# Optimization experiments

Measured on AMD Instinct MI355X. Metric: run time of the kernel, lower is better.

## Reference

```python
import math
import jax, jax.numpy as jnp
from jax import lax

D_MODEL = 1024
BATCH = 8
SEQ = 2048
DEPTH = 2
DEC_BATCH = 32
DEC_SEQ = 1
PAST_LEN = 16384

GROUP_W = D_MODEL // 4
N_PROJ = 9 * GROUP_W
CONV_A_WIDTH = 31
HEAD_DIM = 64
N_HEADS_B = GROUP_W // HEAD_DIM
DIL_CONFIGS = ((128, 1), (512, 4), (2048, 16))
MAX_WINDOW = max(w for w, _ in DIL_CONFIGS)
Q_BLOCK = 128
ATTN_SCALE = 1.0 / math.sqrt(HEAD_DIM)
CONV_C_WIDTH = 3
POOL_WINDOWS = (2, 4, 8, 16)
POOL_GROUP = GROUP_W // len(POOL_WINDOWS)
POOL_STATE = max(POOL_WINDOWS) - 1
FF_DIM = -(-8 * D_MODEL // (3 * 256)) * 256
EPS = 1e-6
NEG = -1e30


def rmsnorm(x, g):
    xf = x.astype(jnp.float32)
    y = xf * lax.rsqrt(jnp.mean(xf * xf, axis=-1, keepdims=True) + EPS)
    return (y * g.astype(jnp.float32)).astype(x.dtype)


def layernorm(x, g, b):
    xf = x.astype(jnp.float32)
    mu = jnp.mean(xf, axis=-1, keepdims=True)
    xc = xf - mu
    y = xc * lax.rsqrt(jnp.mean(xc * xc, axis=-1, keepdims=True) + EPS)
    return (y * g.astype(jnp.float32) + b.astype(jnp.float32)).astype(x.dtype)


def depthwise_causal_conv(xp, w):
    c = xp.shape[-1]
    return lax.conv_general_dilated(xp, w[:, None, :].astype(xp.dtype), window_strides=(1,), padding="VALID",
                                    dimension_numbers=("NWC", "WIO", "NWC"), feature_group_count=c)


def multi_pool(up, pos0):
    n, tot, c = up.shape
    t = tot - POOL_STATE
    uf = up.astype(jnp.float32)
    cs = jnp.concatenate([jnp.zeros((n, 1, c), jnp.float32), jnp.cumsum(uf, axis=1)], axis=1)
    pos = pos0 + jnp.arange(t)
    p1 = POOL_STATE + 1
    outs = []
    for g, w in enumerate(POOL_WINDOWS):
        sl = slice(g * POOL_GROUP, (g + 1) * POOL_GROUP)
        s = cs[:, p1:p1 + t, sl] - cs[:, p1 - w:p1 - w + t, sl]
        cnt = jnp.minimum(w, pos + 1).astype(jnp.float32)[None, :, None]
        outs.append(s / cnt)
    return (jnp.concatenate(outs, axis=-1) - uf[:, POOL_STATE:]).astype(up.dtype)


def band_attn(q, k, v, n_back):
    n, l, h, hd = q.shape
    nb = -(-l // Q_BLOCK)
    lp = nb * Q_BLOCK
    qb = jnp.pad(q, [(0, 0), (0, lp - l), (0, 0), (0, 0)]).reshape(n, nb, Q_BLOCK, h, hd)

    def windows(a):
        ab = jnp.pad(a, [(0, 0), (Q_BLOCK, lp - l), (0, 0), (0, 0)]).reshape(n, nb + 1, Q_BLOCK, h, hd)
        return jnp.concatenate([ab[:, :-1], ab[:, 1:]], axis=2)

    kw, vw = windows(k), windows(v)
    s = jnp.einsum("nbqhd,nbkhd->nbhqk", qb.astype(jnp.float32), kw.astype(jnp.float32)) * ATTN_SCALE
    qi = jnp.arange(Q_BLOCK)[:, None]
    ki = jnp.arange(2 * Q_BLOCK)[None, :] - Q_BLOCK
    rel = qi - ki
    kpos = jnp.arange(nb)[:, None, None] * Q_BLOCK + ki[None]
    mask = (rel >= 0)[None] & (rel <= n_back)[None] & (kpos >= 0)
    s = jnp.where(mask[None, :, None], s, NEG)
    m = jnp.max(s, axis=-1, keepdims=True)
    p = jnp.exp(s - m)
    den = jnp.sum(p, axis=-1)
    o = jnp.einsum("nbhqk,nbkhd->nbqhd", p, vw.astype(jnp.float32))
    den_t = jnp.moveaxis(den, 2, 3)
    lse_t = jnp.moveaxis(m[..., 0] + jnp.log(den), 2, 3)
    o = o / den_t[..., None]
    return o.reshape(n, lp, h, hd)[:, :l], lse_t.reshape(n, lp, h)[:, :l]


def combine_by_denominator(outs, lses):
    w = jax.nn.softmax(jnp.stack(lses, axis=0), axis=0)
    return jnp.einsum("cnth,cnthd->nthd", w, jnp.stack(outs, axis=0))


def dilated_attn_prompt(q, k, v):
    n, s, h, hd = q.shape
    outs, lses = [], []
    for window, dil in DIL_CONFIGS:
        l = s // dil

        def to_sub(a):
            return a.reshape(n, l, dil, h, hd).transpose(0, 2, 1, 3, 4).reshape(n * dil, l, h, hd)

        o, lse = band_attn(to_sub(q), to_sub(k), to_sub(v), window // dil)
        outs.append(o.reshape(n, dil, l, h, hd).transpose(0, 2, 1, 3, 4).reshape(n, s, h, hd))
        lses.append(lse.reshape(n, dil, l, h).transpose(0, 2, 1, 3).reshape(n, s, h))
    return combine_by_denominator(outs, lses)


def dilated_attn_sample(q, kc, vc, buf_len):
    t = q.shape[1]
    qf = q.astype(jnp.float32)
    outs, lses = [], []
    for window, dil in DIL_CONFIGS:
        nk = window // dil + 1
        idx = buf_len + jnp.arange(t)[:, None] - jnp.arange(nk)[None, :] * dil
        valid = idx >= 0
        idc = jnp.maximum(idx, 0)
        kg = jnp.take(kc, idc, axis=1).astype(jnp.float32)
        vg = jnp.take(vc, idc, axis=1).astype(jnp.float32)
        s = jnp.einsum("nthd,ntkhd->nthk", qf, kg) * ATTN_SCALE
        s = jnp.where(valid[None, :, None, :], s, NEG)
        m = jnp.max(s, axis=-1, keepdims=True)
        p = jnp.exp(s - m)
        den = jnp.sum(p, axis=-1)
        o = jnp.einsum("nthk,ntkhd->nthd", p, vg) / den[..., None]
        outs.append(o)
        lses.append(m[..., 0] + jnp.log(den))
    return combine_by_denominator(outs, lses)


def hybrid_mixer(h, pos0, kbuf, vbuf, abuf, cbuf, pbuf, w_in, conv_a_w, conv_a_b, ln_a_g, ln_a_b,
                 conv_c_w, pool_w, pool_scale, w_out):
    n, t, _ = h.shape
    proj = h @ w_in
    a_val, a_gate, q, k, v, c_x, c_b, c_c, d_u = jnp.split(proj, 9, axis=-1)
    ga = a_val * jax.nn.sigmoid(a_gate)
    ap = jnp.concatenate([abuf, ga], axis=1)
    ya = depthwise_causal_conv(ap, conv_a_w) + conv_a_b
    ya = jax.nn.silu(layernorm(ya, ln_a_g, ln_a_b))
    new_a = ap[:, -(CONV_A_WIDTH - 1):]
    q = q.reshape(n, t, N_HEADS_B, HEAD_DIM)
    k = k.reshape(n, t, N_HEADS_B, HEAD_DIM)
    v = v.reshape(n, t, N_HEADS_B, HEAD_DIM)
    if kbuf is None:
        ob = dilated_attn_prompt(q, k, v)
        keep = min(MAX_WINDOW, t)
        new_k, new_v = k[:, t - keep:], v[:, t - keep:]
    else:
        buf_len = kbuf.shape[1]
        kc = jnp.concatenate([kbuf, k], axis=1)
        vc = jnp.concatenate([vbuf, v], axis=1)
        ob = dilated_attn_sample(q, kc, vc, buf_len)
        new_k, new_v = kc[:, -buf_len:], vc[:, -buf_len:]
    ob = ob.reshape(n, t, GROUP_W).astype(h.dtype)
    cp = jnp.concatenate([cbuf, c_c * c_x], axis=1)
    yc = c_b * depthwise_causal_conv(cp, conv_c_w)
    new_c = cp[:, -(CONV_C_WIDTH - 1):]
    pp = jnp.concatenate([pbuf, d_u], axis=1)
    yd = multi_pool(pp, pos0).reshape(n, t, len(POOL_WINDOWS), POOL_GROUP)
    yd = jnp.einsum("ntgc,gce->ntge", yd, pool_w).reshape(n, t, GROUP_W) * pool_scale
    new_p = pp[:, -POOL_STATE:]
    mix = jnp.concatenate([ya, ob, yc, yd], axis=-1) @ w_out
    return mix, (new_k, new_v, new_a, new_c, new_p)


def swiglu(h, w_gu, w_down):
    g, u = jnp.split(h @ w_gu, 2, axis=-1)
    return (jax.nn.silu(g) * u) @ w_down


def trunk(x, pos0, caches, w_in, conv_a_w, conv_a_b, ln_a_g, ln_a_b, conv_c_w, pool_w, pool_scale,
          w_out, norm1_g, norm2_g, w_gu, w_down, final_g):
    n = x.shape[0]
    new = ([], [], [], [], [])
    for l in range(DEPTH):
        if caches is None:
            kb = vb = None
            ab = jnp.zeros((n, CONV_A_WIDTH - 1, GROUP_W), x.dtype)
            cb = jnp.zeros((n, CONV_C_WIDTH - 1, GROUP_W), x.dtype)
            pb = jnp.zeros((n, POOL_STATE, GROUP_W), x.dtype)
        else:
            kb, vb, ab, cb, pb = caches[0][l], caches[1][l], caches[2][l], caches[3][l], caches[4][l]
        h = rmsnorm(x, norm1_g[l])
        mix, st = hybrid_mixer(h, pos0, kb, vb, ab, cb, pb, w_in[l], conv_a_w[l], conv_a_b[l], ln_a_g[l],
                               ln_a_b[l], conv_c_w[l], pool_w[l], pool_scale[l], w_out[l])
        x = x + mix
        x = x + swiglu(rmsnorm(x, norm2_g[l]), w_gu[l], w_down[l])
        for lst, s in zip(new, st):
            lst.append(s)
    y = rmsnorm(x, final_g)
    return y, [jnp.stack(s, axis=0) for s in new]


def setup_inputs(seed: int = 0) -> dict:
    key = jax.random.key(seed)
    ks = jax.random.split(key, 24)
    f32 = jnp.float32
    buf_s = min(MAX_WINDOW, PAST_LEN)
    nrm = lambda k, shape, sc: jax.random.normal(k, shape, f32) * sc
    return {
        "x_prompt": nrm(ks[0], (BATCH, SEQ, D_MODEL), 1.0),
        "x_sample": nrm(ks[1], (DEC_BATCH, DEC_SEQ, D_MODEL), 1.0),
        "cache_win_k": nrm(ks[2], (DEPTH, DEC_BATCH, buf_s, N_HEADS_B, HEAD_DIM), 1.0),
        "cache_win_v": nrm(ks[3], (DEPTH, DEC_BATCH, buf_s, N_HEADS_B, HEAD_DIM), 1.0),
        "state_conv_a": nrm(ks[4], (DEPTH, DEC_BATCH, CONV_A_WIDTH - 1, GROUP_W), 0.5),
        "state_conv_c": nrm(ks[5], (DEPTH, DEC_BATCH, CONV_C_WIDTH - 1, GROUP_W), 1.0),
        "state_pool": nrm(ks[6], (DEPTH, DEC_BATCH, POOL_STATE, GROUP_W), 1.0),
        "w_in": nrm(ks[7], (DEPTH, D_MODEL, N_PROJ), D_MODEL ** -0.5),
        "conv_a_w": nrm(ks[8], (DEPTH, CONV_A_WIDTH, GROUP_W), CONV_A_WIDTH ** -0.5),
        "conv_a_b": nrm(ks[9], (DEPTH, GROUP_W), 0.02),
        "ln_a_g": 1.0 + nrm(ks[10], (DEPTH, GROUP_W), 0.02),
        "ln_a_b": nrm(ks[11], (DEPTH, GROUP_W), 0.02),
        "conv_c_w": nrm(ks[12], (DEPTH, CONV_C_WIDTH, GROUP_W), CONV_C_WIDTH ** -0.5),
        "pool_w": nrm(ks[13], (DEPTH, len(POOL_WINDOWS), POOL_GROUP, POOL_GROUP), POOL_GROUP ** -0.5),
        "pool_scale": 1.0 + nrm(ks[14], (DEPTH, GROUP_W), 0.02),
        "w_out": nrm(ks[15], (DEPTH, D_MODEL, D_MODEL), D_MODEL ** -0.5),
        "norm1_g": 1.0 + nrm(ks[16], (DEPTH, D_MODEL), 0.02),
        "norm2_g": 1.0 + nrm(ks[17], (DEPTH, D_MODEL), 0.02),
        "w_gu": nrm(ks[18], (DEPTH, D_MODEL, 2 * FF_DIM), D_MODEL ** -0.5),
        "w_down": nrm(ks[19], (DEPTH, FF_DIM, D_MODEL), FF_DIM ** -0.5),
        "final_g": 1.0 + nrm(ks[20], (D_MODEL,), 0.02),
    }


def reference(x_prompt, x_sample, cache_win_k, cache_win_v, state_conv_a, state_conv_c, state_pool,
              w_in, conv_a_w, conv_a_b, ln_a_g, ln_a_b, conv_c_w, pool_w, pool_scale, w_out,
              norm1_g, norm2_g, w_gu, w_down, final_g):
    y_prompt, st_p = trunk(x_prompt, 0, None, w_in, conv_a_w, conv_a_b, ln_a_g, ln_a_b, conv_c_w, pool_w,
                           pool_scale, w_out, norm1_g, norm2_g, w_gu, w_down, final_g)
    caches = (cache_win_k, cache_win_v, state_conv_a, state_conv_c, state_pool)
    y_sample, st_s = trunk(x_sample, PAST_LEN, caches, w_in, conv_a_w, conv_a_b, ln_a_g, ln_a_b, conv_c_w,
                           pool_w, pool_scale, w_out, norm1_g, norm2_g, w_gu, w_down, final_g)
    k_p, v_p, a_p, c_p, p_p = st_p
    k_s, v_s, a_s, c_s, p_s = st_s
    return (y_prompt, y_sample, k_p, v_p, a_p, c_p, p_p, k_s, v_s, a_s, c_s, p_s)
```

## Files before the change

kernel.hip:

```cpp
#include <hip/hip_runtime.h>
#include <cstdio>
#include <cstdint>

constexpr int DM = 1024, NPROJ = 2304, FFD = 2816, NGU = 5632, GW = 256;
constexpr int NB = 8, SEQ = 2048, MP = NB * SEQ, MS = 32, MPAD = 16640, DEPTH = 2, BUF = 2048;
constexpr float EPSN = 1e-6f;
constexpr int C_AV = 0, C_AG = 256, C_Q = 512, C_K = 768, C_V = 1024, C_CX = 1280, C_CB = 1536, C_CC = 1792, C_DU = 2048;
constexpr size_t O_Y = 0, O_YS = 16777216, O_KP = 16809984, O_VP = 25198592, O_AP = 33587200, O_CP = 33710080, O_PP = 33718272,
                 O_KS = 33779712, O_VS = 67334144, O_AS = 100888576, O_CS = 101380096, O_PS = 101412864, O_END = 101658624;
namespace pg8 {
#define PG8_LAS __attribute__((address_space(3)))
typedef unsigned short bf16_t;
typedef short bf16x8 __attribute__((ext_vector_type(8)));
typedef float f32x4 __attribute__((ext_vector_type(4)));
typedef unsigned u32x4 __attribute__((ext_vector_type(4)));
constexpr int BM = 256, BK = 64, HALF = 128, HTB = HALF * BK * 2  , STAGE_BYTES = 8 * HTB, NXCD = 8, WGM = 8;

__host__ __device__ __forceinline__ int lds_byte(int r, int c) { const int st = (r >> 4) * 2 + (c >> 5), rr = r & 15, cc = c & 31, ob = rr * 64 + cc * 2; return st * 1024 + (ob ^ (((ob >> 9) & 1) << 5)); }
__host__ __device__ __forceinline__ void stage_rc(int b, int& R, int& C) { const int st = b / 1024, sb = b % 1024, swz = sb ^ (((sb >> 9) & 1) << 5); R = (st >> 1) * 16 + swz / 64; C = (st & 1) * 32 + (swz % 64) / 2; }
__host__ __device__ __forceinline__ int perm32(int rho) { const int n = rho >> 4, i = rho & 15; return 8 * (i >> 2) + 4 * n + (i & 3); }

struct Unit { int pm, pn; };
struct Gemm { const bf16_t* A; const bf16_t* Bt; int M, N, K; };

struct StaticOrder {
    int nM, nN, nwg, G, c;
    __host__ __device__ void init(int M, int N, int G_, int c_) { nM = M / BM; nN = N / BM; nwg = nM * nN; G = G_; c = c_; }
    __host__ __device__ bool next(int i, Unit& u) const {
        const long L = (long)i * G + c; if (L >= nwg) return false;
        int wgid = (int)L; { const int q = nwg / NXCD, r = nwg % NXCD, xcd = wgid % NXCD, off = wgid / NXCD; wgid = (xcd < r ? xcd * (q + 1) : r * (q + 1) + (xcd - r) * q) + off; }
        const int nig = WGM * nN, gid = wgid / nig, fm = gid * WGM, gsz = (nM - fm) < WGM ? (nM - fm) : WGM;
        u.pm = fm + ((wgid % nig) % gsz); u.pn = (wgid % nig) / gsz; return true;
    }
    __device__ __forceinline__ void a_ready(const Unit&) const {}
    __device__ __forceinline__ void done(const Unit&) const {}
};
__device__ __forceinline__ unsigned cvt_pk_bf16(float lo, float hi) { unsigned r; asm volatile("v_cvt_pk_bf16_f32 %0, %1, %2" : "=v"(r) : "v"(lo), "v"(hi)); return r; }
typedef float f32x2 __attribute__((ext_vector_type(2)));
__device__ __forceinline__ float row_rs(const float* part, int row, int fq) {
    const f32x4 p = *(const f32x4*)(part + (size_t)row * 16 + 4 * fq);
    float s = (p[0] + p[1]) + (p[2] + p[3]);
    s += __shfl_xor(s, 16); s += __shfl_xor(s, 32);
    return __builtin_amdgcn_rsqf(s * (1.0f / 1024.0f) + 1e-6f);
}
struct EpiProj {
    static constexpr bool PERM = true, AFTER_DRAIN = false;
    bf16_t* proj; const float* part; float* kp; float* vp; float* ks; float* vs; int mp, ldp;
    __device__ __forceinline__ void operator()(const f32x4 (&acc)[2][2][4][2], const Unit& u, int wr, int wc, int fr, int fq) const {
        const int row0 = u.pm * BM + wr * 64 + fr, cw = wc * 32 + 8 * fq;
        const bool iskv = (u.pn == 3) || (u.pn == 4);
        float* kvp = (u.pn == 3) ? kp : vp; float* kvs = (u.pn == 3) ? ks : vs;
#pragma unroll
        for (int ai = 0; ai < 2; ++ai)
#pragma unroll
            for (int m = 0; m < 4; ++m) {
                const int row = row0 + ai * HALF + m * 16;
                const float r = row_rs(part, row, fq);
                bf16_t* rowp = proj + (size_t)row * ldp + u.pn * BM + cw;
#pragma unroll
                for (int bj = 0; bj < 2; ++bj) {
                    const f32x4 v0 = acc[ai][bj][m][0] * r, v1 = acc[ai][bj][m][1] * r;
                    u32x4 w; w.x = cvt_pk_bf16(v0[0], v0[1]); w.y = cvt_pk_bf16(v0[2], v0[3]); w.z = cvt_pk_bf16(v1[0], v1[1]); w.w = cvt_pk_bf16(v1[2], v1[3]);
                    *(u32x4*)(rowp + bj * HALF) = w;
                    if (iskv) {
                        const int c = bj * HALF + cw;
                        if (row < mp) { float* d = kvp + (size_t)row * 256 + c; *(f32x4*)d = v0; *(f32x4*)(d + 4) = v1; }
                        else if (row < mp + 32) { float* d = kvs + ((size_t)(row - mp) * 2048 + 2047) * 256 + c; *(f32x4*)d = v0; *(f32x4*)(d + 4) = v1; }
                    }
                }
            }
    }
};
struct EpiRes {
    static constexpr bool PERM = true, AFTER_DRAIN = false;
    const float* basep; const float* bases; float* X; bf16_t* xnb; float* part; int mp;
    __device__ __forceinline__ void operator()(const f32x4 (&acc)[2][2][4][2], const Unit& u, int wr, int wc, int fr, int fq) const {
        const int row0 = u.pm * BM + wr * 64 + fr, colt = u.pn * BM + wc * 32 + 8 * fq;
#pragma unroll
        for (int ai = 0; ai < 2; ++ai)
#pragma unroll
            for (int m = 0; m < 4; ++m) {
                const int row = row0 + ai * HALF + m * 16;
                const float* bp = row < mp ? basep + (size_t)row * 1024 : (row < mp + 32 ? bases + (size_t)(row - mp) * 1024 : nullptr);
                float ss = 0.f;
#pragma unroll
                for (int bj = 0; bj < 2; ++bj) {
                    const int c = colt + bj * HALF;
                    f32x4 v0 = acc[ai][bj][m][0], v1 = acc[ai][bj][m][1];
                    if (bp) { v0 += *(const f32x4*)(bp + c); v1 += *(const f32x4*)(bp + c + 4); }
                    float* xo = X + (size_t)row * 1024 + c; *(f32x4*)xo = v0; *(f32x4*)(xo + 4) = v1;
                    u32x4 w; w.x = cvt_pk_bf16(v0[0], v0[1]); w.y = cvt_pk_bf16(v0[2], v0[3]); w.z = cvt_pk_bf16(v1[0], v1[1]); w.w = cvt_pk_bf16(v1[2], v1[3]);
                    *(u32x4*)(xnb + (size_t)row * 1024 + c) = w;
                    ss += (v0[0] * v0[0] + v0[1] * v0[1]) + (v0[2] * v0[2] + v0[3] * v0[3]) + (v1[0] * v1[0] + v1[1] * v1[1]) + (v1[2] * v1[2] + v1[3] * v1[3]);
                }
                ss += __shfl_xor(ss, 16); ss += __shfl_xor(ss, 32);
                if (fq == 0) part[(size_t)row * 16 + u.pn * 4 + wc] = ss;
            }
    }
};
struct EpiSwiGLU {
    static constexpr bool PERM = true, AFTER_DRAIN = false;
    bf16_t* act; const float* part; int lda;
    __device__ __forceinline__ void operator()(const f32x4 (&acc)[2][2][4][2], const Unit& u, int wr, int wc, int fr, int fq) const {
        const int row0 = u.pm * BM + wr * 64 + fr, colt = u.pn * HALF + wc * 32 + 8 * fq;
#pragma unroll
        for (int ai = 0; ai < 2; ++ai)
#pragma unroll
            for (int m = 0; m < 4; ++m) {
                const int row = row0 + ai * HALF + m * 16;
                const float r = row_rs(part, row, fq);
                float o[8];
#pragma unroll
                for (int n = 0; n < 2; ++n)
#pragma unroll
                    for (int j = 0; j < 4; ++j) {
                        const float g = acc[ai][0][m][n][j] * r, uu = acc[ai][1][m][n][j] * r;
                        o[4 * n + j] = g * __builtin_amdgcn_rcpf(1.0f + __expf(-g)) * uu;
                    }
                u32x4 w; w.x = cvt_pk_bf16(o[0], o[1]); w.y = cvt_pk_bf16(o[2], o[3]); w.z = cvt_pk_bf16(o[4], o[5]); w.w = cvt_pk_bf16(o[6], o[7]);
                *(u32x4*)(act + (size_t)row * lda + colt) = w;
            }
    }
};

template <class Epi, class Sched, bool ALIGN_EPI = false, bool SP2 = false>
__device__ __forceinline__ void gemm_phase(PG8_LAS unsigned char* lds, const Gemm g, const Sched& S, const Epi& E, const int tid) {
    const int wid = __builtin_amdgcn_readfirstlane(tid >> 6), lane = tid & 63, wr = wid >> 2, wc = wid & 3, fr = lane & 15, fq = lane >> 4;
    const int K = g.K, nt = K / BK;
    unsigned voffA[2], voffB[2];
#pragma unroll
    for (int i = 0; i < 2; ++i) { int R, C; stage_rc(tid * 16 + i * 8192, R, C); const int Rb = Epi::PERM ? ((R & ~31) + perm32(R & 31)) : R;
        voffA[i] = (unsigned)(R * K + C) * 2u; voffB[i] = (unsigned)(Rb * K + C) * 2u; }
    const size_t kstep = (size_t)(BK * 2);
    const size_t hstep = (size_t)HALF * K * 2;
    const size_t tstep = 2 * hstep;
    const unsigned ldsw = (unsigned)wid * 1024u;
    const int aoff = lds_byte(wr * 64 + fr, fq * 8), boff = lds_byte(wc * 32 + fr, fq * 8);
#define PG8_SA(b, h) (((b) * 2 + (h)) * HTB)
#define PG8_SB(b, h) ((4 + (b) * 2 + (h)) * HTB)
#define PG8_STAGE(bufoff, gbase, voff) do { _Pragma("unroll") for (int _i = 0; _i < 2; ++_i) \
        __builtin_amdgcn_global_load_lds((const unsigned*)((const char*)(gbase) + (voff)[_i]), (PG8_LAS unsigned*)(lds + (bufoff) + ldsw + _i * 8192), 16, 0, 0); } while (0)
#define PG8_LDA(dst, b, h) do { _Pragma("unroll") for (int m = 0; m < 4; ++m) _Pragma("unroll") for (int k = 0; k < 2; ++k) dst[m][k] = *(const PG8_LAS bf16x8*)(lds + PG8_SA(b, h) + aoff + m * 2048 + k * 1024); } while (0)
#define PG8_LDB(dst, b, h) do { _Pragma("unroll") for (int n = 0; n < 2; ++n) _Pragma("unroll") for (int k = 0; k < 2; ++k) dst[n][k] = *(const PG8_LAS bf16x8*)(lds + PG8_SB(b, h) + boff + n * 2048 + k * 1024); } while (0)
#define PG8_MMA(ai, bj, At, Bt) do { __builtin_amdgcn_s_setprio(1); _Pragma("unroll") for (int m = 0; m < 4; ++m) _Pragma("unroll") for (int n = 0; n < 2; ++n) _Pragma("unroll") for (int k = 0; k < 2; ++k) \
        acc[ai][bj][m][n] = __builtin_amdgcn_mfma_f32_16x16x32_bf16(Bt[n][k], At[m][k], acc[ai][bj][m][n], 0, 0, 0); __builtin_amdgcn_s_setprio(0); } while (0)
#define PG8_WAIT_V(n) asm volatile("s_waitcnt vmcnt(" #n ")" ::: "memory")
#define PG8_WAIT_L(n) asm volatile("s_waitcnt lgkmcnt(" #n ")" ::: "memory")
#define PG8_BAR __builtin_amdgcn_s_barrier()
#define PG8_SCHED __builtin_amdgcn_sched_barrier(0)
    Unit cur, nxt; int ui = 0;
    if (!S.next(0, cur)) return;
    f32x4 acc[2][2][4][2];
#pragma unroll
    for (int a = 0; a < 2; ++a)
#pragma unroll
        for (int b = 0; b < 2; ++b)
#pragma unroll
            for (int m = 0; m < 4; ++m)
#pragma unroll
                for (int n = 0; n < 2; ++n) acc[a][b][m][n] = (f32x4){0.f, 0.f, 0.f, 0.f};
    bf16x8 At[4][2], B0[2][2], B1[2][2];
    const char* cA = (const char*)g.A + (size_t)cur.pm * tstep; const char* cB = (const char*)g.Bt + (size_t)cur.pn * tstep;
    S.a_ready(cur);
    if constexpr (SP2) {
        PG8_STAGE(PG8_SB(0, 0), cB, voffB); PG8_STAGE(PG8_SB(0, 1), cB + hstep, voffB); PG8_STAGE(PG8_SA(0, 0), cA, voffA); PG8_STAGE(PG8_SA(0, 1), cA + hstep, voffA);
        if (wr == 1) PG8_BAR;
        PG8_WAIT_V(2); PG8_BAR;
        PG8_STAGE(PG8_SB(1, 0), cB + kstep, voffB); PG8_STAGE(PG8_SA(1, 0), cA + kstep, voffA); PG8_STAGE(PG8_SB(1, 1), cB + hstep + kstep, voffB);
        PG8_WAIT_V(6); PG8_BAR;
    } else {
        PG8_STAGE(PG8_SB(0, 0), cB, voffB); PG8_STAGE(PG8_SA(0, 0), cA, voffA); PG8_STAGE(PG8_SB(0, 1), cB + hstep, voffB); PG8_STAGE(PG8_SA(0, 1), cA + hstep, voffA);
        if (wr == 1) PG8_BAR;
        PG8_WAIT_V(4); PG8_BAR;
        PG8_STAGE(PG8_SB(1, 0), cB + kstep, voffB); PG8_STAGE(PG8_SA(1, 0), cA + kstep, voffA); PG8_STAGE(PG8_SB(1, 1), cB + hstep + kstep, voffB);
        PG8_WAIT_V(6); PG8_BAR;
    }
    for (;;) {
        const bool has_next = S.next(ui + 1, nxt);
        const char* nA = has_next ? (const char*)g.A + (size_t)nxt.pm * tstep : cA; const char* nB = has_next ? (const char*)g.Bt + (size_t)nxt.pn * tstep : cB;
        for (int t = 0; t < nt; t += 2) {
            const bool last = (t == nt - 2);
            const char* a1 = cA + (size_t)(t + 1) * kstep;
            const char* a2 = last ? nA : cA + (size_t)(t + 2) * kstep; const char* b2 = last ? nB : cB + (size_t)(t + 2) * kstep;
            const char* a3 = a2 + kstep; const char* b3 = b2 + kstep;
            if (last && has_next) S.a_ready(nxt);
            if constexpr (SP2) {
            PG8_LDB(B0, 0, 0); PG8_LDB(B1, 0, 1); PG8_SCHED; PG8_LDA(At, 0, 0); PG8_STAGE(PG8_SA(1, 1), a1 + hstep, voffA);
            PG8_WAIT_V(8); PG8_WAIT_L(0); PG8_BAR; PG8_MMA(0, 0, At, B0); PG8_MMA(0, 1, At, B1); PG8_BAR; PG8_SCHED;
            PG8_LDA(At, 0, 1); PG8_STAGE(PG8_SB(0, 0), b2, voffB); PG8_STAGE(PG8_SB(0, 1), b2 + hstep, voffB); PG8_STAGE(PG8_SA(0, 0), a2, voffA);
            PG8_WAIT_V(8); PG8_WAIT_L(0); PG8_BAR; PG8_MMA(1, 0, At, B0); PG8_MMA(1, 1, At, B1); PG8_BAR; PG8_SCHED;
            PG8_LDB(B0, 1, 0); PG8_LDB(B1, 1, 1); PG8_SCHED; PG8_LDA(At, 1, 0); PG8_STAGE(PG8_SA(0, 1), a2 + hstep, voffA);
            PG8_WAIT_V(8); PG8_WAIT_L(0); PG8_BAR; PG8_MMA(0, 0, At, B0); PG8_MMA(0, 1, At, B1); PG8_BAR; PG8_SCHED;
            PG8_LDA(At, 1, 1); PG8_STAGE(PG8_SB(1, 0), b3, voffB); PG8_STAGE(PG8_SB(1, 1), b3 + hstep, voffB); PG8_STAGE(PG8_SA(1, 0), a3, voffA);
            PG8_WAIT_V(8); PG8_WAIT_L(0); PG8_BAR; PG8_MMA(1, 0, At, B0); PG8_MMA(1, 1, At, B1); PG8_BAR; PG8_SCHED;
            } else {
            PG8_LDB(B0, 0, 0); PG8_SCHED; PG8_LDA(At, 0, 0); PG8_STAGE(PG8_SA(1, 1), a1 + hstep, voffA);
            PG8_WAIT_L(8); PG8_BAR; PG8_WAIT_L(0); PG8_MMA(0, 0, At, B0); PG8_BAR; PG8_SCHED;
            PG8_LDB(B1, 0, 1); PG8_STAGE(PG8_SB(0, 0), b2, voffB);
            PG8_BAR; PG8_WAIT_L(0); PG8_MMA(0, 1, At, B1); PG8_BAR;
            PG8_LDA(At, 0, 1); PG8_STAGE(PG8_SA(0, 0), a2, voffA);
            PG8_BAR; PG8_WAIT_L(0); PG8_MMA(1, 0, At, B0); PG8_BAR; PG8_SCHED;
            PG8_STAGE(PG8_SB(0, 1), b2 + hstep, voffB);
            PG8_WAIT_V(6); PG8_BAR; PG8_MMA(1, 1, At, B1); PG8_BAR;
            PG8_LDB(B0, 1, 0); PG8_SCHED; PG8_LDA(At, 1, 0); PG8_STAGE(PG8_SA(0, 1), a2 + hstep, voffA);
            PG8_WAIT_L(8); PG8_BAR; PG8_WAIT_L(0); PG8_MMA(0, 0, At, B0); PG8_BAR; PG8_SCHED;
            PG8_LDB(B1, 1, 1); PG8_STAGE(PG8_SB(1, 0), b3, voffB);
            PG8_BAR; PG8_WAIT_L(0); PG8_MMA(0, 1, At, B1); PG8_BAR;
            PG8_LDA(At, 1, 1); PG8_STAGE(PG8_SA(1, 0), a3, voffA);
            PG8_BAR; PG8_WAIT_L(0); PG8_MMA(1, 0, At, B0); PG8_BAR; PG8_SCHED;
            PG8_STAGE(PG8_SB(1, 1), b3 + hstep, voffB);
            PG8_WAIT_V(6); PG8_BAR; PG8_MMA(1, 1, At, B1); PG8_BAR;
            }
        }
        if constexpr (ALIGN_EPI) { if (wr == 0) PG8_BAR; }
        if constexpr (!Epi::AFTER_DRAIN) { E(acc, cur, wr, wc, fr, fq); S.done(cur); }
        if (!has_next) break;
#pragma unroll
        for (int a = 0; a < 2; ++a)
#pragma unroll
            for (int b = 0; b < 2; ++b)
#pragma unroll
                for (int m = 0; m < 4; ++m)
#pragma unroll
                    for (int n = 0; n < 2; ++n) acc[a][b][m][n] = (f32x4){0.f, 0.f, 0.f, 0.f};
        cur = nxt; cA = nA; cB = nB; ++ui;
        if constexpr (ALIGN_EPI) { if (wr == 1) PG8_BAR; }
    }
    PG8_WAIT_V(0);
    if constexpr (!ALIGN_EPI) { if (wr == 0) PG8_BAR; }
    PG8_BAR;
    if constexpr (Epi::AFTER_DRAIN) { E.fused(acc, cur, wr, wc, fr, fq, lds, wid, lane); S.done(cur); }
#undef PG8_SA
#undef PG8_SB
#undef PG8_STAGE
#undef PG8_LDA
#undef PG8_LDB
#undef PG8_MMA
#undef PG8_WAIT_V
#undef PG8_WAIT_L
#undef PG8_BAR
#undef PG8_SCHED
}
// ... 380 lines not shown
#pragma unroll
        for (int t = 0; t < 16; ++t) yp[(half * 16 + t) * 256 + c] = acc[t];
    }
    __syncthreads();
    {
        const f32x4 g4 = *(const GAS f32x4*)(F.inp(I_LNG) + l * 256 + 4 * lane), b4 = *(const GAS f32x4*)(F.inp(I_LNB) + l * 256 + 4 * lane);
#pragma unroll
        for (int tt = 0; tt < 4; ++tt) { const int tok = F.wave * 4 + tt;
            const f32x4 xv = *(LAS f32x4*)(yp + tok * 256 + 4 * lane);
            const float mean = wave_sum((xv.x + xv.y) + (xv.z + xv.w)) * (1.f / 256.f);
            const f32x4 d = xv - mean;
            const float var = wave_sum((d.x * d.x + d.y * d.y) + (d.z * d.z + d.w * d.w)) * (1.f / 256.f);
            const float rstd = __builtin_amdgcn_rsqf(var + EPSN);
            f32x4 y = d * rstd * g4 + b4;
            y.x *= sigmoidf_(y.x); y.y *= sigmoidf_(y.y); y.z *= sigmoidf_(y.z); y.w *= sigmoidf_(y.w);
            v2u w; w.x = pk2(y.x, y.y); w.y = pk2(y.z, y.w);
            *(GAS v2u*)(mix + (rowb + t0 + tok) * DM + 4 * lane) = w; }
    }
    for (int it = tid; it < 32 * 32; it += NWAVES * 64) {
        const int tok = it >> 5, ch = it & 31, t = t0 + tok; const size_t row = rowb + t;
        const bf16* pr = proj + row * NPROJ + ch * 8;
        {
            float cb8[8], cx[3][8];
            unpack8(*(const GAS v4u*)(pr + C_CB), cb8);
#pragma unroll
            for (int k = 0; k < 3; ++k) {
                if (t - k >= 0) { float a8[8], c8[8]; unpack8(*(const GAS v4u*)(pr - (size_t)k * NPROJ + C_CX), a8); unpack8(*(const GAS v4u*)(pr - (size_t)k * NPROJ + C_CC), c8);
#pragma unroll
                    for (int e = 0; e < 8; ++e) cx[k][e] = a8[e] * c8[e];
                } else {
#pragma unroll
                    for (int e = 0; e < 8; ++e) cx[k][e] = 0.f; } }
            const float* cw = F.inp(I_CCW) + (size_t)l * 3 * 256 + ch * 8;
            float o[8];
#pragma unroll
            for (int e = 0; e < 8; ++e) o[e] = cb8[e] * (cw[e] * cx[2][e] + cw[256 + e] * cx[1][e] + cw[512 + e] * cx[0][e]);
            *(GAS v4u*)(mix + row * DM + 512 + ch * 8) = pack8(o);
            if (t >= SEQ - 2) { float* d = F.out + O_CP + ((size_t)(l * NB + b) * 2 + (t - (SEQ - 2))) * 256 + ch * 8;
                *(GAS f32x4*)d = (f32x4){cx[0][0], cx[0][1], cx[0][2], cx[0][3]}; *(GAS f32x4*)(d + 4) = (f32x4){cx[0][4], cx[0][5], cx[0][6], cx[0][7]}; }
        }
        {
            const int w = 2 << (ch >> 3);
            float u0[8], s8[8];
            unpack8(*(const GAS v4u*)(pr + C_DU), u0);
#pragma unroll
            for (int e = 0; e < 8; ++e) s8[e] = u0[e];
            for (int k = 1; k < w; ++k) if (t - k >= 0) { float uk[8]; unpack8(*(const GAS v4u*)(pr - (size_t)k * NPROJ + C_DU), uk);
#pragma unroll
                for (int e = 0; e < 8; ++e) s8[e] += uk[e]; }
            const float cnt = (float)(w < t + 1 ? w : t + 1), ic = 1.0f / cnt;
            float o[8];
#pragma unroll
            for (int e = 0; e < 8; ++e) o[e] = s8[e] * ic - u0[e];
            *(GAS v4u*)(mix + row * DM + 768 + ch * 8) = pack8(o);
            if (t >= SEQ - 15) { float* d = F.out + O_PP + ((size_t)(l * NB + b) * 15 + (t - (SEQ - 15))) * 256 + ch * 8;
                *(GAS f32x4*)d = (f32x4){u0[0], u0[1], u0[2], u0[3]}; *(GAS f32x4*)(d + 4) = (f32x4){u0[4], u0[5], u0[6], u0[7]}; }
        }
        {
            const int h = ch >> 3;
            const float l0 = lse[((size_t)0 * MPAD + row) * 4 + h], l1 = lse[((size_t)1 * MPAD + row) * 4 + h], l2 = lse[((size_t)2 * MPAD + row) * 4 + h];
            const float mx = fmaxf(fmaxf(l0, l1), l2);
            float e0 = __expf(l0 - mx), e1 = __expf(l1 - mx), e2 = __expf(l2 - mx); const float inv = 1.0f / (e0 + e1 + e2);
            e0 *= inv; e1 *= inv; e2 *= inv;
            const float* a0 = atto + ((size_t)0 * MPAD + row) * 256 + ch * 8; const float* a1 = a0 + (size_t)MPAD * 256; const float* a2 = a1 + (size_t)MPAD * 256;
            float o[8];
#pragma unroll
            for (int q4 = 0; q4 < 2; ++q4) { const f32x4 x0 = *(const GAS f32x4*)(a0 + 4 * q4), x1 = *(const GAS f32x4*)(a1 + 4 * q4), x2 = *(const GAS f32x4*)(a2 + 4 * q4);
                const f32x4 y = x0 * e0 + x1 * e1 + x2 * e2; o[4 * q4] = y.x; o[4 * q4 + 1] = y.y; o[4 * q4 + 2] = y.z; o[4 * q4 + 3] = y.w; }
            *(GAS v4u*)(mix + row * DM + 256 + ch * 8) = pack8(o);
        }
    }
    __syncthreads();
}
__device__ __forceinline__ void mixer_sample_row(Frame& F, int l, int b) {
    const bf16* proj = (const bf16*)(F.ws + WS_PROJ); bf16* mix = (bf16*)(F.ws + WS_MIX);
    const float* atto = (const float*)(F.ws + WS_ATTO); const float* lse = (const float*)(F.ws + WS_LSE);
    const int lane = F.lane, c4 = 4 * lane; const size_t row = MP + b;
    const bf16* pr = proj + row * NPROJ + c4;
    auto ld4 = [&](int col, float* f) { const v2u w = *(const GAS v2u*)(pr + col); f[0] = bflo(w.x); f[1] = bfhi(w.x); f[2] = bflo(w.y); f[3] = bfhi(w.y); };
    auto st4 = [&](int col, const float* f) { v2u w; w.x = pk2(f[0], f[1]); w.y = pk2(f[2], f[3]); *(GAS v2u*)(mix + row * DM + col + c4) = w; };
    {
        float a[4], g[4], gn[4]; ld4(C_AV, a); ld4(C_AG, g);
#pragma unroll
        for (int e = 0; e < 4; ++e) gn[e] = a[e] * sigmoidf_(g[e]);
        const float* st = F.inp(I_SA) + ((size_t)(l * 32 + b) * 30) * 256 + c4;
        const float* cw = F.inp(I_CAW) + (size_t)l * 31 * 256 + c4;
        float* so = F.out + O_AS + ((size_t)(l * 32 + b) * 30) * 256 + c4;
        f32x4 acc = *(const GAS f32x4*)(F.inp(I_CAB) + l * 256 + c4);
        for (int jj = 0; jj < 30; ++jj) { const f32x4 sv = *(const GAS f32x4*)(st + jj * 256), wv = *(const GAS f32x4*)(cw + jj * 256); acc += sv * wv; if (jj >= 1) *(GAS f32x4*)(so + (jj - 1) * 256) = sv; }
        const f32x4 wl = *(const GAS f32x4*)(cw + 30 * 256), gv = (f32x4){gn[0], gn[1], gn[2], gn[3]};
        acc += wl * gv; *(GAS f32x4*)(so + 29 * 256) = gv;
        const float mean = wave_sum((acc.x + acc.y) + (acc.z + acc.w)) * (1.f / 256.f);
        const f32x4 d = acc - mean;
        const float var = wave_sum((d.x * d.x + d.y * d.y) + (d.z * d.z + d.w * d.w)) * (1.f / 256.f);
        const float rstd = __builtin_amdgcn_rsqf(var + EPSN);
        const f32x4 g4 = *(const GAS f32x4*)(F.inp(I_LNG) + l * 256 + c4), b4 = *(const GAS f32x4*)(F.inp(I_LNB) + l * 256 + c4);
        f32x4 y = d * rstd * g4 + b4;
        float o[4] = {y.x * sigmoidf_(y.x), y.y * sigmoidf_(y.y), y.z * sigmoidf_(y.z), y.w * sigmoidf_(y.w)};
        st4(0, o);
    }
    {
        float x[4], cb[4], cc[4]; ld4(C_CX, x); ld4(C_CB, cb); ld4(C_CC, cc);
        const float* st = F.inp(I_SC) + ((size_t)(l * 32 + b) * 2) * 256 + c4;
        const float* cw = F.inp(I_CCW) + (size_t)l * 3 * 256 + c4;
        float* so = F.out + O_CS + ((size_t)(l * 32 + b) * 2) * 256 + c4;
        const f32x4 s0 = *(const GAS f32x4*)st, s1 = *(const GAS f32x4*)(st + 256), w0 = *(const GAS f32x4*)cw, w1 = *(const GAS f32x4*)(cw + 256), w2 = *(const GAS f32x4*)(cw + 512);
        const f32x4 cxn = (f32x4){x[0] * cc[0], x[1] * cc[1], x[2] * cc[2], x[3] * cc[3]};
        const f32x4 y = (f32x4){cb[0], cb[1], cb[2], cb[3]} * (w0 * s0 + w1 * s1 + w2 * cxn);
        *(GAS f32x4*)so = s1; *(GAS f32x4*)(so + 256) = cxn;
        float o[4] = {y.x, y.y, y.z, y.w}; st4(512, o);
    }
    {
        float u[4]; ld4(C_DU, u);
        const float* st = F.inp(I_SP) + ((size_t)(l * 32 + b) * 15) * 256 + c4;
        float* so = F.out + O_PS + ((size_t)(l * 32 + b) * 15) * 256 + c4;
        const int w = 2 << (lane >> 4);
        f32x4 s = (f32x4){u[0], u[1], u[2], u[3]};
        for (int jj = 0; jj < 15; ++jj) { const f32x4 sv = *(const GAS f32x4*)(st + jj * 256); if (15 - jj < w) s += sv; if (jj >= 1) *(GAS f32x4*)(so + (jj - 1) * 256) = sv; }
        *(GAS f32x4*)(so + 14 * 256) = (f32x4){u[0], u[1], u[2], u[3]};
        const float iw = 1.0f / (float)w;
        float o[4] = {s.x * iw - u[0], s.y * iw - u[1], s.z * iw - u[2], s.w * iw - u[3]}; st4(768, o);
    }
    {
        const int h = lane >> 4;
        const float l0 = lse[((size_t)0 * MPAD + row) * 4 + h], l1 = lse[((size_t)1 * MPAD + row) * 4 + h], l2 = lse[((size_t)2 * MPAD + row) * 4 + h];
        const float mx = fmaxf(fmaxf(l0, l1), l2);
        float e0 = __expf(l0 - mx), e1 = __expf(l1 - mx), e2 = __expf(l2 - mx); const float inv = 1.0f / (e0 + e1 + e2);
        e0 *= inv; e1 *= inv; e2 *= inv;
        const float* a0 = atto + ((size_t)0 * MPAD + row) * 256 + c4;
        const f32x4 y = *(const GAS f32x4*)a0 * e0 + *(const GAS f32x4*)(a0 + (size_t)MPAD * 256) * e1 + *(const GAS f32x4*)(a0 + (size_t)2 * MPAD * 256) * e2;
        float o[4] = {y.x, y.y, y.z, y.w}; st4(256, o);
    }
}
__device__ __forceinline__ void mixer_phase(Frame F, int l) {
    launder(F); asm volatile("" : "+s"(l));
    for (int tile = F.vcu; tile < NB * 64; tile += F.G) mixer_prompt_tile(F, l, tile);
    const int gw = F.vcu * NWAVES + F.wave, NGW = F.G * NWAVES;
    for (int b = gw; b < MS; b += NGW) mixer_sample_row(F, l, b);
}
__device__ __forceinline__ void final_phase(Frame F) {
    launder(F);
    const float* X = (const float*)(F.ws + WS_X); const float* part = (const float*)(F.ws + WS_PART1);
    const int gw = F.vcu * NWAVES + F.wave, NGW = F.G * NWAVES;
    for (int m = gw; m < MP + MS; m += NGW) {
        const float pv = F.lane < 16 ? part[(size_t)m * 16 + F.lane] : 0.f;
        const float rs = __builtin_amdgcn_rsqf(wave_sum(pv) * (1.0f / 1024.0f) + EPSN);
        float* o = m < MP ? F.out + O_Y + (size_t)m * DM : F.out + O_YS + (size_t)(m - MP) * DM;
#pragma unroll
        for (int j = 0; j < 4; ++j) { const f32x4 v = ((const GAS f32x4*)(X + (size_t)m * DM))[F.lane + 64 * j], g = ((const GAS f32x4*)F.inp(I_FG))[F.lane + 64 * j];
            ((GAS f32x4*)o)[F.lane + 64 * j] = v * rs * g; }
    }
}

__device__ __forceinline__ void phase_inproj(Frame F, int l) {
    launder(F); asm volatile("" : "+s"(l));
    const bf16* wl = (const bf16*)(F.ws + WS_W + (size_t)l * W_LAYER);
    pg8::Gemm g{(const bf16*)(F.ws + WS_XB), wl + W_IN / 2, MPAD, NPROJ, DM}; pg8::StaticOrder S; S.init(MPAD, NPROJ, F.G, (int)blockIdx.x);
    pg8::EpiProj E{(bf16*)(F.ws + WS_PROJ), (const float*)(F.ws + WS_PART1), F.out + O_KP + (size_t)l * MP * 256, F.out + O_VP + (size_t)l * MP * 256,
                   F.out + O_KS + (size_t)l * 32 * BUF * 256, F.out + O_VS + (size_t)l * 32 * BUF * 256, MP, NPROJ};
    pg8::gemm_phase<pg8::EpiProj, pg8::StaticOrder, true, true>(F.lds + RING_OFF, g, S, E, F.tid);
}
__device__ __forceinline__ void phase_outproj(Frame F, int l) {
    launder(F); asm volatile("" : "+s"(l));
    const bf16* wl = (const bf16*)(F.ws + WS_W + (size_t)l * W_LAYER); float* X = (float*)(F.ws + WS_X);
    pg8::Gemm g{(const bf16*)(F.ws + WS_MIX), wl + W_OUT / 2, MPAD, DM, DM}; pg8::StaticOrder S; S.init(MPAD, DM, F.G, (int)blockIdx.x);
    pg8::EpiRes E{l == 0 ? F.inp(I_XP) : X, l == 0 ? F.inp(I_XS) : X + (size_t)MP * DM, X, (bf16*)(F.ws + WS_X1B), (float*)(F.ws + WS_PART2), MP};
    pg8::gemm_phase<pg8::EpiRes, pg8::StaticOrder, true, true>(F.lds + RING_OFF, g, S, E, F.tid);
}
__device__ __forceinline__ void phase_gateup(Frame F, int l) {
    launder(F); asm volatile("" : "+s"(l));
    const bf16* wl = (const bf16*)(F.ws + WS_W + (size_t)l * W_LAYER);
    pg8::Gemm g{(const bf16*)(F.ws + WS_X1B), wl + W_GU / 2, MPAD, NGU, DM}; pg8::StaticOrder S; S.init(MPAD, NGU, F.G, (int)blockIdx.x);
    pg8::EpiSwiGLU E{(bf16*)(F.ws + WS_ACT), (const float*)(F.ws + WS_PART2), FFD};
    pg8::gemm_phase<pg8::EpiSwiGLU, pg8::StaticOrder, true, true>(F.lds + RING_OFF, g, S, E, F.tid);
}
__device__ __forceinline__ void phase_down(Frame F, int l) {
    launder(F); asm volatile("" : "+s"(l));
    const bf16* wl = (const bf16*)(F.ws + WS_W + (size_t)l * W_LAYER); float* X = (float*)(F.ws + WS_X);
    pg8::Gemm g{(const bf16*)(F.ws + WS_ACT), wl + W_DN / 2, MPAD, DM, FFD}; pg8::StaticOrder S; S.init(MPAD, DM, F.G, (int)blockIdx.x);
    pg8::EpiRes E{X, X + (size_t)MP * DM, X, (bf16*)(F.ws + WS_XB), (float*)(F.ws + WS_PART1), MP};
    pg8::gemm_phase<pg8::EpiRes, pg8::StaticOrder, true, true>(F.lds + RING_OFF, g, S, E, F.tid);
}

__global__ void __launch_bounds__(NWAVES * 64, 2) fwd_megakernel(Args args) {
    extern __shared__ __attribute__((aligned(16))) unsigned char lds[];
    Frame F;
    F.lds = (LAS unsigned char*)lds;
    F.tid = threadIdx.x; F.lane = F.tid & 63; F.wave = __builtin_amdgcn_readfirstlane(F.tid >> 6);
    F.G = gridDim.x; { const int bx = blockIdx.x; F.vcu = (F.G % 8 == 0) ? (bx % 8) * (F.G / 8) + bx / 8 : bx; }
    F.ka = (kaptr_t)__builtin_amdgcn_kernarg_segment_ptr();
    F.out = args.out; F.ws = args.ws;
    for (int u = F.tid; u < (LDS_BYTES - LDSCTL_OFF) / 4; u += NWAVES * 64) ((LAS unsigned*)(F.lds + LDSCTL_OFF))[u] = 0u;
    __syncthreads();
    XcdBarrier bar = xcd_barrier_post((unsigned*)(F.ws + WS_CTL) + CW_BAR, (volatile LAS unsigned*)(F.lds + MISC_OFF) + 8);
#define GRID_BAR() xcd_barrier(bar)

#if !defined(PH) || (PH & 1)
    p0_prologue(F);
#endif
    GRID_BAR();
#pragma unroll 1
    for (int l = 0; l < DEPTH; ++l) {
#if !defined(PH) || (PH & 2)
        phase_inproj(F, l);
#endif
        GRID_BAR();
#if !defined(PH) || (PH & 4)
        attn_phase(F, l);
#endif
        GRID_BAR();
#if !defined(PH) || (PH & 8)
        mixer_phase(F, l);
#endif
        GRID_BAR();
#if !defined(PH) || (PH & 16)
        phase_outproj(F, l);
#endif
        GRID_BAR();
#if !defined(PH) || (PH & 32)
        phase_gateup(F, l);
#endif
        GRID_BAR();
#if !defined(PH) || (PH & 64)
        phase_down(F, l);
#endif
        GRID_BAR();
    }
#if !defined(PH) || (PH & 128)
    final_phase(F);
#endif
}

extern "C" void kernel_launch(void* const* d_in, const int* in_sizes, int n_in, void* d_out, int out_size, void* d_ws, size_t ws_size, hipStream_t stream) {
    static int grid = 0;
    if (grid == 0) {
        if (n_in != 21 || (size_t)out_size != O_END || ws_size < WS_END) { fprintf(stderr, "kernel_launch: unexpected shapes: n_in %d out %d ws %zu\n", n_in, out_size, ws_size); grid = -1; return; }
        int dev = 0, cus = 0, per_cu = 0;
        if (hipGetDevice(&dev) != hipSuccess || hipDeviceGetAttribute(&cus, hipDeviceAttributeMultiprocessorCount, dev) != hipSuccess) { fprintf(stderr, "kernel_launch: device query failed\n"); grid = -1; return; }
        if (hipFuncSetAttribute((const void*)fwd_megakernel, hipFuncAttributeMaxDynamicSharedMemorySize, LDS_BYTES) != hipSuccess) { fprintf(stderr, "kernel_launch: hipFuncSetAttribute failed\n"); grid = -1; return; }
        if (hipOccupancyMaxActiveBlocksPerMultiprocessor(&per_cu, (const void*)fwd_megakernel, NWAVES * 64, LDS_BYTES) != hipSuccess || per_cu < 1) { fprintf(stderr, "kernel_launch: occupancy query says %d blocks per CU\n", per_cu); grid = -1; (void)hipGetLastError(); return; }
        grid = cus;
    }
    if (grid < 0) return;
    if (hipMemsetAsync((char*)d_ws + WS_CTL, 0, CTL_ZERO_BYTES, stream) != hipSuccess) { fprintf(stderr, "kernel_launch: memset failed\n"); return; }
    Args a{};
    for (int i = 0; i < 21; ++i) a.in[i] = (const float*)d_in[i];
    a.out = (float*)d_out; a.ws = (unsigned char*)d_ws;
    void* kargs[] = {&a};
    hipError_t e = hipLaunchCooperativeKernel((const void*)fwd_megakernel, dim3(grid), dim3(NWAVES * 64), kargs, LDS_BYTES, stream);
    if (e != hipSuccess) fprintf(stderr, "kernel_launch: cooperative launch failed: %s (grid %d)\n", hipGetErrorString(e), grid);
}
```

Baseline: 1.701 ms.

## Split 32 decode rows out of padded big GEMMs into dedicated mini-GEMM path

The large tiled GEMMs (in-proj, out-proj, gate-up, down) previously ran over a padded M of 16640 rows so that the 32 decode-sample rows rode along in a mostly empty extra 256-row tile. Now they run on exactly the prompt rows, and the 32 sample rows are handled by a separate MFMA mini-GEMM. It splits K across 8 waves, reduces through LDS, and runs on the blocks from the end of the grid. This removes the wasted padded-tile work and the per-row branching in the epilogues, at the cost of a second code path and extra LDS syncs. DUP macros for duplicating phases are added for timing experiments.

```diff
diff --git a/kernel.hip b/kernel.hip
--- a/kernel.hip
+++ b/kernel.hip
@@ -45,11 +45,11 @@
 }
 struct EpiProj {
     static constexpr bool PERM = true, AFTER_DRAIN = false;
-    bf16_t* proj; const float* part; float* kp; float* vp; float* ks; float* vs; int mp, ldp;
+    bf16_t* proj; const float* part; float* kp; float* vp; int ldp;
     __device__ __forceinline__ void operator()(const f32x4 (&acc)[2][2][4][2], const Unit& u, int wr, int wc, int fr, int fq) const {
         const int row0 = u.pm * BM + wr * 64 + fr, cw = wc * 32 + 8 * fq;
         const bool iskv = (u.pn == 3) || (u.pn == 4);
-        float* kvp = (u.pn == 3) ? kp : vp; float* kvs = (u.pn == 3) ? ks : vs;
+        float* kvp = (u.pn == 3) ? kp : vp;
 #pragma unroll
         for (int ai = 0; ai < 2; ++ai)
 #pragma unroll
@@ -64,8 +64,7 @@
                     *(u32x4*)(rowp + bj * HALF) = w;
                     if (iskv) {
                         const int c = bj * HALF + cw;
-                        if (row < mp) { float* d = kvp + (size_t)row * 256 + c; *(f32x4*)d = v0; *(f32x4*)(d + 4) = v1; }
-                        else if (row < mp + 32) { float* d = kvs + ((size_t)(row - mp) * 2048 + 2047) * 256 + c; *(f32x4*)d = v0; *(f32x4*)(d + 4) = v1; }
+                        float* d = kvp + (size_t)row * 256 + c; *(f32x4*)d = v0; *(f32x4*)(d + 4) = v1;
                     }
                 }
             }
@@ -73,7 +72,7 @@
 };
 struct EpiRes {
     static constexpr bool PERM = true, AFTER_DRAIN = false;
-    const float* basep; const float* bases; float* X; bf16_t* xnb; float* part; int mp;
+    const float* basep; float* X; bf16_t* xnb; float* part;
     __device__ __forceinline__ void operator()(const f32x4 (&acc)[2][2][4][2], const Unit& u, int wr, int wc, int fr, int fq) const {
         const int row0 = u.pm * BM + wr * 64 + fr, colt = u.pn * BM + wc * 32 + 8 * fq;
 #pragma unroll
@@ -81,13 +80,13 @@
 #pragma unroll
             for (int m = 0; m < 4; ++m) {
                 const int row = row0 + ai * HALF + m * 16;
-                const float* bp = row < mp ? basep + (size_t)row * 1024 : (row < mp + 32 ? bases + (size_t)(row - mp) * 1024 : nullptr);
+                const float* bp = basep + (size_t)row * 1024;
                 float ss = 0.f;
 #pragma unroll
                 for (int bj = 0; bj < 2; ++bj) {
                     const int c = colt + bj * HALF;
                     f32x4 v0 = acc[ai][bj][m][0], v1 = acc[ai][bj][m][1];
-                    if (bp) { v0 += *(const f32x4*)(bp + c); v1 += *(const f32x4*)(bp + c + 4); }
+                    v0 += *(const f32x4*)(bp + c); v1 += *(const f32x4*)(bp + c + 4);
                     float* xo = X + (size_t)row * 1024 + c; *(f32x4*)xo = v0; *(f32x4*)(xo + 4) = v1;
                     u32x4 w; w.x = cvt_pk_bf16(v0[0], v0[1]); w.y = cvt_pk_bf16(v0[2], v0[3]); w.z = cvt_pk_bf16(v1[0], v1[1]); w.w = cvt_pk_bf16(v1[2], v1[3]);
                     *(u32x4*)(xnb + (size_t)row * 1024 + c) = w;
@@ -774,34 +773,119 @@
     }
 }
 
+template <int NH, int KW>
+__device__ __forceinline__ void mini_gemm(const bf16* A, int lda, const bf16* B0, const bf16* B1, int ldb, LAS float* red, int tid, f32x4 (&res)[NH]) {
+    const int lane = tid & 63, wave = __builtin_amdgcn_readfirstlane(tid >> 6), c = lane & 31, hh = lane >> 5, k0 = wave * KW;
+    constexpr int NBLK = 2 * NH, W = 64 * NH;
+    f32x16 acc[NBLK];
+#pragma unroll
+    for (int nb = 0; nb < NBLK; ++nb)
+#pragma unroll
+        for (int i = 0; i < 16; ++i) acc[nb][i] = 0.f;
+    const bf16* ap = A + (size_t)c * lda + k0 + 8 * hh;
+    const bf16* bp[NBLK];
+#pragma unroll
+    for (int nb = 0; nb < NBLK; ++nb) bp[nb] = (nb < 2 ? B0 + (size_t)(32 * nb + c) * ldb : B1 + (size_t)(32 * (nb - 2) + c) * ldb) + k0 + 8 * hh;
+#pragma unroll 2
+    for (int s = 0; s < KW / 16; ++s) {
+        const bf16x8 a = *(const GAS bf16x8*)(ap + 16 * s);
+#pragma unroll
+        for (int nb = 0; nb < NBLK; ++nb) { const bf16x8 b = *(const GAS bf16x8*)(bp[nb] + 16 * s); acc[nb] = __builtin_amdgcn_mfma_f32_32x32x16_bf16(a, b, acc[nb], 0, 0, 0); }
+    }
+#pragma unroll
+    for (int nb = 0; nb < NBLK; ++nb)
+#pragma unroll
+        for (int i = 0; i < 16; ++i) red[(wave * 32 + crow(i, hh)) * W + 32 * nb + c] = acc[nb][i];
+    __syncthreads();
+    const int row = tid >> 4, c4 = (tid & 15) * 4;
+#pragma unroll
+    for (int h = 0; h < NH; ++h) { f32x4 v = (f32x4){0.f, 0.f, 0.f, 0.f};
+#pragma unroll
+        for (int w = 0; w < 8; ++w) v += *(LAS f32x4*)(red + (w * 32 + row) * W + 64 * h + c4);
+        res[h] = v; }
+    __syncthreads();
+}
+__device__ __forceinline__ float row_rs16(const float* part, int row) {
+    const GAS f32x4* p = (const GAS f32x4*)(part + (size_t)row * 16);
+    const f32x4 a = p[0], b = p[1], c = p[2], d = p[3];
+    const float s = ((a.x + a.y) + (a.z + a.w)) + ((b.x + b.y) + (b.z + b.w)) + ((c.x + c.y) + (c.z + c.w)) + ((d.x + d.y) + (d.z + d.w));
+    return __builtin_amdgcn_rsqf(s * (1.0f / 1024.0f) + EPSN);
+}
+__device__ __forceinline__ void sample_inproj(const Frame& F, int l) {
+    const bf16* wl = (const bf16*)(F.ws + WS_W + (size_t)l * W_LAYER) + W_IN / 2;
+    const int row = F.tid >> 4, c4 = (F.tid & 15) * 4;
+    for (int j = F.G - 1 - (int)blockIdx.x; j < NPROJ / 64; j += F.G) {
+        f32x4 res[1];
+        mini_gemm<1, DM / 8>((const bf16*)(F.ws + WS_XB) + (size_t)MP * DM, DM, wl + (size_t)(64 * j) * DM, nullptr, DM, (LAS float*)(F.lds + RING_OFF), F.tid, res);
+        const float r = row_rs16((const float*)(F.ws + WS_PART1), MP + row);
+        const f32x4 v = res[0] * r; const int col = 64 * j + c4;
+        v2u w; w.x = pk2(v.x, v.y); w.y = pk2(v.z, v.w);
+        *(GAS v2u*)((bf16*)(F.ws + WS_PROJ) + (size_t)(MP + row) * NPROJ + col) = w;
+        if (col >= C_K && col < C_K + 512) {
+            float* d = F.out + (col < C_V ? O_KS : O_VS) + (size_t)l * 32 * BUF * 256 + ((size_t)row * BUF + (BUF - 1)) * 256 + (col & 255);
+            *(GAS f32x4*)d = v; }
+    }
+}
+template <int KW>
+__device__ __forceinline__ void sample_res(const Frame& F, const bf16* A, int lda, const bf16* Bt, const float* base, bf16* xnb, float* part) {
+    const int row = F.tid >> 4, c4 = (F.tid & 15) * 4; float* X = (float*)(F.ws + WS_X);
+    for (int j = F.G - 1 - (int)blockIdx.x; j < DM / 64; j += F.G) {
+        f32x4 res[1];
+        mini_gemm<1, KW>(A + (size_t)MP * lda, lda, Bt + (size_t)(64 * j) * lda, nullptr, lda, (LAS float*)(F.lds + RING_OFF), F.tid, res);
+        const int col = 64 * j + c4;
+        const f32x4 v = res[0] + *(const GAS f32x4*)(base + (size_t)row * DM + col);
+        *(GAS f32x4*)(X + (size_t)(MP + row) * DM + col) = v;
+        v2u w; w.x = pk2(v.x, v.y); w.y = pk2(v.z, v.w);
+        *(GAS v2u*)(xnb + (size_t)(MP + row) * DM + col) = w;
+        float ss = (v.x * v.x + v.y * v.y) + (v.z * v.z + v.w * v.w);
+        ss += __shfl_xor(ss, 1); ss += __shfl_xor(ss, 2); ss += __shfl_xor(ss, 4); ss += __shfl_xor(ss, 8);
+        if ((F.tid & 15) == 0) part[(size_t)(MP + row) * 16 + j] = ss;
+    }
+}
+__device__ __forceinline__ void sample_gateup(const Frame& F, int l) {
+    const bf16* wl = (const bf16*)(F.ws + WS_W + (size_t)l * W_LAYER) + W_GU / 2;
+    const int row = F.tid >> 4, c4 = (F.tid & 15) * 4;
+    for (int j = F.G - 1 - (int)blockIdx.x; j < FFD / 64; j += F.G) {
+        f32x4 res[2]; const int pn = j >> 1, half = j & 1;
+        mini_gemm<2, DM / 8>((const bf16*)(F.ws + WS_X1B) + (size_t)MP * DM, DM, wl + (size_t)(256 * pn + 64 * half) * DM, wl + (size_t)(256 * pn + 128 + 64 * half) * DM, DM, (LAS float*)(F.lds + RING_OFF), F.tid, res);
+        const float r = row_rs16((const float*)(F.ws + WS_PART2), MP + row);
+        const f32x4 g = res[0] * r, u = res[1] * r;
+        v2u w; w.x = pk2(g.x * sigmoidf_(g.x) * u.x, g.y * sigmoidf_(g.y) * u.y); w.y = pk2(g.z * sigmoidf_(g.z) * u.z, g.w * sigmoidf_(g.w) * u.w);
+        *(GAS v2u*)((bf16*)(F.ws + WS_ACT) + (size_t)(MP + row) * FFD + 64 * j + c4) = w;
+    }
+}
+
 __device__ __forceinline__ void phase_inproj(Frame F, int l) {
     launder(F); asm volatile("" : "+s"(l));
     const bf16* wl = (const bf16*)(F.ws + WS_W + (size_t)l * W_LAYER);
-    pg8::Gemm g{(const bf16*)(F.ws + WS_XB), wl + W_IN / 2, MPAD, NPROJ, DM}; pg8::StaticOrder S; S.init(MPAD, NPROJ, F.G, (int)blockIdx.x);
-    pg8::EpiProj E{(bf16*)(F.ws + WS_PROJ), (const float*)(F.ws + WS_PART1), F.out + O_KP + (size_t)l * MP * 256, F.out + O_VP + (size_t)l * MP * 256,
-                   F.out + O_KS + (size_t)l * 32 * BUF * 256, F.out + O_VS + (size_t)l * 32 * BUF * 256, MP, NPROJ};
+    pg8::Gemm g{(const bf16*)(F.ws + WS_XB), wl + W_IN / 2, MP, NPROJ, DM}; pg8::StaticOrder S; S.init(MP, NPROJ, F.G, (int)blockIdx.x);
+    pg8::EpiProj E{(bf16*)(F.ws + WS_PROJ), (const float*)(F.ws + WS_PART1), F.out + O_KP + (size_t)l * MP * 256, F.out + O_VP + (size_t)l * MP * 256, NPROJ};
     pg8::gemm_phase<pg8::EpiProj, pg8::StaticOrder, true, true>(F.lds + RING_OFF, g, S, E, F.tid);
+    sample_inproj(F, l);
 }
 __device__ __forceinline__ void phase_outproj(Frame F, int l) {
     launder(F); asm volatile("" : "+s"(l));
     const bf16* wl = (const bf16*)(F.ws + WS_W + (size_t)l * W_LAYER); float* X = (float*)(F.ws + WS_X);
-    pg8::Gemm g{(const bf16*)(F.ws + WS_MIX), wl + W_OUT / 2, MPAD, DM, DM}; pg8::StaticOrder S; S.init(MPAD, DM, F.G, (int)blockIdx.x);
-    pg8::EpiRes E{l == 0 ? F.inp(I_XP) : X, l == 0 ? F.inp(I_XS) : X + (size_t)MP * DM, X, (bf16*)(F.ws + WS_X1B), (float*)(F.ws + WS_PART2), MP};
+    pg8::Gemm g{(const bf16*)(F.ws + WS_MIX), wl + W_OUT / 2, MP, DM, DM}; pg8::StaticOrder S; S.init(MP, DM, F.G, (int)blockIdx.x);
+    pg8::EpiRes E{l == 0 ? F.inp(I_XP) : X, X, (bf16*)(F.ws + WS_X1B), (float*)(F.ws + WS_PART2)};
     pg8::gemm_phase<pg8::EpiRes, pg8::StaticOrder, true, true>(F.lds + RING_OFF, g, S, E, F.tid);
+    sample_res<DM / 8>(F, (const bf16*)(F.ws + WS_MIX), DM, wl + W_OUT / 2, l == 0 ? F.inp(I_XS) : X + (size_t)MP * DM, (bf16*)(F.ws + WS_X1B), (float*)(F.ws + WS_PART2));
 }
 __device__ __forceinline__ void phase_gateup(Frame F, int l) {
     launder(F); asm volatile("" : "+s"(l));
     const bf16* wl = (const bf16*)(F.ws + WS_W + (size_t)l * W_LAYER);
-    pg8::Gemm g{(const bf16*)(F.ws + WS_X1B), wl + W_GU / 2, MPAD, NGU, DM}; pg8::StaticOrder S; S.init(MPAD, NGU, F.G, (int)blockIdx.x);
+    pg8::Gemm g{(const bf16*)(F.ws + WS_X1B), wl + W_GU / 2, MP, NGU, DM}; pg8::StaticOrder S; S.init(MP, NGU, F.G, (int)blockIdx.x);
     pg8::EpiSwiGLU E{(bf16*)(F.ws + WS_ACT), (const float*)(F.ws + WS_PART2), FFD};
     pg8::gemm_phase<pg8::EpiSwiGLU, pg8::StaticOrder, true, true>(F.lds + RING_OFF, g, S, E, F.tid);
+    sample_gateup(F, l);
 }
 __device__ __forceinline__ void phase_down(Frame F, int l) {
     launder(F); asm volatile("" : "+s"(l));
     const bf16* wl = (const bf16*)(F.ws + WS_W + (size_t)l * W_LAYER); float* X = (float*)(F.ws + WS_X);
-    pg8::Gemm g{(const bf16*)(F.ws + WS_ACT), wl + W_DN / 2, MPAD, DM, FFD}; pg8::StaticOrder S; S.init(MPAD, DM, F.G, (int)blockIdx.x);
-    pg8::EpiRes E{X, X + (size_t)MP * DM, X, (bf16*)(F.ws + WS_XB), (float*)(F.ws + WS_PART1), MP};
+    pg8::Gemm g{(const bf16*)(F.ws + WS_ACT), wl + W_DN / 2, MP, DM, FFD}; pg8::StaticOrder S; S.init(MP, DM, F.G, (int)blockIdx.x);
+    pg8::EpiRes E{X, X, (bf16*)(F.ws + WS_XB), (float*)(F.ws + WS_PART1)};
     pg8::gemm_phase<pg8::EpiRes, pg8::StaticOrder, true, true>(F.lds + RING_OFF, g, S, E, F.tid);
+    sample_res<FFD / 8>(F, (const bf16*)(F.ws + WS_ACT), FFD, wl + W_DN / 2, X + (size_t)MP * DM, (bf16*)(F.ws + WS_XB), (float*)(F.ws + WS_PART1));
 }
 
 __global__ void __launch_bounds__(NWAVES * 64, 2) fwd_megakernel(Args args) {
@@ -821,20 +905,32 @@
     p0_prologue(F);
 #endif
     GRID_BAR();
+#if defined(DUP) && (DUP & 1)
+    p0_prologue(F); GRID_BAR();
+#endif
 #pragma unroll 1
     for (int l = 0; l < DEPTH; ++l) {
 #if !defined(PH) || (PH & 2)
         phase_inproj(F, l);
 #endif
         GRID_BAR();
+#if defined(DUP) && (DUP & 2)
+        phase_inproj(F, l); GRID_BAR();
+#endif
 #if !defined(PH) || (PH & 4)
         attn_phase(F, l);
 #endif
         GRID_BAR();
+#if defined(DUP) && (DUP & 4)
+        attn_phase(F, l); GRID_BAR();
+#endif
 #if !defined(PH) || (PH & 8)
         mixer_phase(F, l);
 #endif
         GRID_BAR();
+#if defined(DUP) && (DUP & 8)
+        mixer_phase(F, l); GRID_BAR();
+#endif
 #if !defined(PH) || (PH & 16)
         phase_outproj(F, l);
 #endif
@@ -843,6 +939,9 @@
         phase_gateup(F, l);
 #endif
         GRID_BAR();
+#if defined(DUP) && (DUP & 32)
+        phase_gateup(F, l); GRID_BAR();
+#endif
 #if !defined(PH) || (PH & 64)
         phase_down(F, l);
 #endif
```

Result: faster. 1.560 ms (-8.3%).
